# Kernel optimization log

Measured on AMD Instinct MI355X. Metric: run time of the kernel, lower is better.

## Reference

```python
"""Two-layer hybrid streaming-encoder trunk with Hymba-style meta tokens.

Input  x: (BATCH, SEQ, D_MODEL) float32. Output: (BATCH, SEQ, D_MODEL).
16 learned meta tokens are prepended (total length L = SEQ + 16), pass through
every layer and are dropped before the output. Frames are grouped in chunks of
CHUNK positions; the meta tokens form their own leading partial chunk.
Layer 0 (even): pre-RMSNorm -> one combined input projection split into a
  Conformer convolution group (GLU -> causal depthwise conv w=31 -> LayerNorm ->
  swish) and a multi-scale trailing-pool group (windows 2/4/8/16, mean minus
  self, per-group linear map, per-channel scale); the two outputs are
  concatenated into one output projection; residual add.
Layer 1 (odd): pre-RMSNorm -> chunk-causal gated linear attention (GLA, low-rank
  forget gate, per-head RMSNorm, swish output gate) -> output projection;
  residual add.
Every layer: pre-RMSNorm -> squared-ReLU MLP (4*D_MODEL) -> residual add.
Final RMSNorm.
"""
import jax, jax.numpy as jnp
from jax import lax
import numpy as np

D_MODEL = 1024
BATCH = 4
SEQ = 4096
DEPTH = 2

CHUNK = 64
N_META = 16
D_FF = 4 * D_MODEL
EPS = 1e-5

CONV_DIM = D_MODEL // 2
CONV_WIDTH = 31
POOL_DIM = D_MODEL // 2
POOL_WINDOWS = (2, 4, 8, 16)
POOL_GROUP = POOL_DIM // len(POOL_WINDOWS)
EVEN_IN = 2 * CONV_DIM + POOL_DIM
EVEN_MIX = CONV_DIM + POOL_DIM

GLA_HEADS = 4
GLA_DK = D_MODEL // 2
GLA_DV = D_MODEL
GLA_HK = GLA_DK // GLA_HEADS
GLA_HV = GLA_DV // GLA_HEADS
GLA_GATE_RANK = 16
GLA_GATE_NORM = 16.0
ODD_IN = 2 * GLA_DK + 2 * GLA_DV + GLA_GATE_RANK

N_EVEN = (DEPTH + 1) // 2
N_ODD = DEPTH // 2


def rms_norm(x, g):
    xf = x.astype(jnp.float32)
    y = xf * lax.rsqrt(jnp.mean(xf * xf, axis=-1, keepdims=True) + EPS)
    return (y * g.astype(jnp.float32)).astype(x.dtype)


def layer_norm(x, g, b):
    xf = x.astype(jnp.float32)
    mu = jnp.mean(xf, axis=-1, keepdims=True)
    xc = xf - mu
    y = xc * lax.rsqrt(jnp.mean(xc * xc, axis=-1, keepdims=True) + EPS)
    return (y * g.astype(jnp.float32) + b.astype(jnp.float32)).astype(x.dtype)


def causal_depthwise_conv(u, w, b):
    c = u.shape[-1]
    lhs = jnp.pad(u, ((0, 0), (CONV_WIDTH - 1, 0), (0, 0)))
    out = lax.conv_general_dilated(
        lhs, w[:, None, :].astype(u.dtype), window_strides=(1,), padding="VALID",
        dimension_numbers=("NWC", "WIO", "NWC"), feature_group_count=c)
    return out + b.astype(u.dtype)


def trailing_mean_minus_self(u, window):
    L = u.shape[1]
    uf = u.astype(jnp.float32)
    csum = jnp.cumsum(uf, axis=1)
    cpad = jnp.pad(csum, ((0, 0), (1, 0), (0, 0)))
    lower = jnp.pad(cpad[:, :L - window + 1], ((0, 0), (window - 1, 0), (0, 0)))
    count = jnp.minimum(jnp.arange(L) + 1, window).astype(jnp.float32)[None, :, None]
    return ((csum - lower) / count - uf).astype(u.dtype)


def conv_pool_mixer(h, w_in, conv_w, conv_b, ln_g, ln_b, pool_w, pool_scale, w_out):
    bsz, L, _ = h.shape
    z = h @ w_in
    a_in, p_in = z[..., :2 * CONV_DIM], z[..., 2 * CONV_DIM:]
    a = a_in[..., :CONV_DIM] * jax.nn.sigmoid(a_in[..., CONV_DIM:])
    a = causal_depthwise_conv(a, conv_w, conv_b)
    a = jax.nn.silu(layer_norm(a, ln_g, ln_b))
    groups = [trailing_mean_minus_self(p_in[..., i * POOL_GROUP:(i + 1) * POOL_GROUP], w)
              for i, w in enumerate(POOL_WINDOWS)]
    p = jnp.stack(groups, axis=2)
    p = jnp.einsum("blgc,gcd->blgd", p, pool_w).reshape(bsz, L, POOL_DIM) * pool_scale
    return jnp.concatenate([a, p], axis=-1) @ w_out


def gla_mixer(h, w_in, gate_w2, gate_b, head_g, w_out):
    bsz, L, _ = h.shape
    z = h @ w_in
    split_at = np.cumsum([GLA_DK, GLA_DK, GLA_DV, GLA_DV]).tolist()
    q, k, v, g, r = jnp.split(z, split_at, axis=-1)
    log_a = jax.nn.log_sigmoid((r @ gate_w2 + gate_b).astype(jnp.float32)) / GLA_GATE_NORM
    pad = (-L) % CHUNK
    n_chunks = (L + pad) // CHUNK

    def to_chunks(t, hd):
        t = jnp.pad(t.astype(jnp.float32), ((0, 0), (pad, 0), (0, 0)))
        return t.reshape(bsz, n_chunks, CHUNK, GLA_HEADS, hd).transpose(1, 0, 3, 2, 4)

    qc = to_chunks(q * (GLA_HK ** -0.5), GLA_HK)
    kc = to_chunks(k, GLA_HK)
    vc = to_chunks(v, GLA_HV)
    lac = to_chunks(log_a, GLA_HK)
    cum = jnp.cumsum(lac, axis=3)
    total = cum[:, :, :, -1]
    k_dec = kc * jnp.exp(total[:, :, :, None, :] - cum)

    def step(state, inp):
        q_i, k_i, v_i, tot_i = inp
        state = jnp.exp(tot_i)[..., None] * state + jnp.einsum("bhck,bhcv->bhkv", k_i, v_i)
        o_i = jnp.einsum("bhck,bhkv->bhcv", q_i, state)
        return state, o_i

    s0 = jnp.zeros((bsz, GLA_HEADS, GLA_HK, GLA_HV), jnp.float32)
    _, o = lax.scan(step, s0, (qc, k_dec, vc, total))
    o = o.transpose(1, 0, 3, 2, 4).reshape(bsz, n_chunks * CHUNK, GLA_HEADS, GLA_HV)[:, pad:]
    o = rms_norm(o, head_g).reshape(bsz, L, GLA_DV)
    o = o * jax.nn.silu(g.astype(jnp.float32))
    return o.astype(h.dtype) @ w_out


def squared_relu_mlp(u, w1, w2):
    a = jax.nn.relu(u @ w1)
    return (a * a) @ w2


def setup_inputs(seed: int = 0) -> dict:
    key = jax.random.key(seed)
    ks = jax.random.split(key, 21)
    f32 = jnp.float32
    nrm = lambda k, shape, scale: jax.random.normal(k, shape, f32) * scale
    return {
        "x": nrm(ks[0], (BATCH, SEQ, D_MODEL), 1.0),
        "meta_tokens": nrm(ks[1], (N_META, D_MODEL), 1.0),
        "mix_norm_g": 1.0 + nrm(ks[2], (DEPTH, D_MODEL), 0.02),
        "ffn_norm_g": 1.0 + nrm(ks[3], (DEPTH, D_MODEL), 0.02),
        "ffn_w1": nrm(ks[4], (DEPTH, D_MODEL, D_FF), D_MODEL ** -0.5),
        "ffn_w2": nrm(ks[5], (DEPTH, D_FF, D_MODEL), D_FF ** -0.5),
        "cp_w_in": nrm(ks[6], (N_EVEN, D_MODEL, EVEN_IN), D_MODEL ** -0.5),
        "cp_conv_w": nrm(ks[7], (N_EVEN, CONV_WIDTH, CONV_DIM), CONV_WIDTH ** -0.5),
        "cp_conv_b": nrm(ks[8], (N_EVEN, CONV_DIM), 0.02),
        "cp_ln_g": 1.0 + nrm(ks[9], (N_EVEN, CONV_DIM), 0.02),
        "cp_ln_b": nrm(ks[10], (N_EVEN, CONV_DIM), 0.02),
        "cp_pool_w": nrm(ks[11], (N_EVEN, len(POOL_WINDOWS), POOL_GROUP, POOL_GROUP), POOL_GROUP ** -0.5),
        "cp_pool_scale": 1.0 + nrm(ks[12], (N_EVEN, POOL_DIM), 0.02),
        "cp_w_out": nrm(ks[13], (N_EVEN, EVEN_MIX, D_MODEL), EVEN_MIX ** -0.5),
        "gla_w_in": nrm(ks[14], (N_ODD, D_MODEL, ODD_IN), D_MODEL ** -0.5),
        "gla_gate_w2": nrm(ks[15], (N_ODD, GLA_GATE_RANK, GLA_DK), GLA_GATE_RANK ** -0.5),
        "gla_gate_b": nrm(ks[16], (N_ODD, GLA_DK), 0.02),
        "gla_head_g": 1.0 + nrm(ks[17], (N_ODD, GLA_HV), 0.02),
        "gla_w_out": nrm(ks[18], (N_ODD, GLA_DV, D_MODEL), GLA_DV ** -0.5),
        "final_norm_g": 1.0 + nrm(ks[19], (D_MODEL,), 0.02),
    }


def reference(x, meta_tokens, mix_norm_g, ffn_norm_g, ffn_w1, ffn_w2, cp_w_in, cp_conv_w,
              cp_conv_b, cp_ln_g, cp_ln_b, cp_pool_w, cp_pool_scale, cp_w_out, gla_w_in,
              gla_gate_w2, gla_gate_b, gla_head_g, gla_w_out, final_norm_g):
    bsz = x.shape[0]
    meta = jnp.broadcast_to(meta_tokens[None].astype(x.dtype), (bsz, N_META, D_MODEL))
    h = jnp.concatenate([meta, x], axis=1)
    for i in range(DEPTH):
        j = i // 2
        u = rms_norm(h, mix_norm_g[i])
        if i % 2 == 0:
            h = h + conv_pool_mixer(u, cp_w_in[j], cp_conv_w[j], cp_conv_b[j], cp_ln_g[j],
                                    cp_ln_b[j], cp_pool_w[j], cp_pool_scale[j], cp_w_out[j])
        else:
            h = h + gla_mixer(u, gla_w_in[j], gla_gate_w2[j], gla_gate_b[j], gla_head_g[j],
                              gla_w_out[j])
        u = rms_norm(h, ffn_norm_g[i])
        h = h + squared_relu_mlp(u, ffn_w1[i], ffn_w2[i])
    return rms_norm(h[:, N_META:], final_norm_g)
```

## Files before the change

kernel.hip:

```cpp
#include <hip/hip_runtime.h>
#include <cstdio>
#include <cstdint>

#define LAS __attribute__((address_space(3)))
typedef unsigned short bf16;
typedef short bf16x8 __attribute__((ext_vector_type(8)));
typedef short bf16x4 __attribute__((ext_vector_type(4)));
typedef float f32x4 __attribute__((ext_vector_type(4)));
typedef float f32x2 __attribute__((ext_vector_type(2)));
typedef unsigned u32x4 __attribute__((ext_vector_type(4)));
typedef unsigned u32x2 __attribute__((ext_vector_type(2)));
typedef __bf16 bf16x2_t __attribute__((ext_vector_type(2)));

constexpr int NB = 4, SEQ = 4096, D = 1024, FF = 4096, M = NB * SEQ, NMETA = 16;
constexpr int ZN0 = 1536;
constexpr int GN = 3072, GNR = 3088;
constexpr int NCH = SEQ / 64;
constexpr float EPS = 1e-5f;
constexpr int NTHREADS = 512, NWAVES = 8;

constexpr size_t MiB = 1u << 20;
constexpr size_t WS_CTL = 0, CTL_ZERO_BYTES = 1 * MiB;
constexpr size_t WS_SSQ = 1 * MiB;
constexpr size_t WS_R = 2 * MiB;
// ... 8 lines not shown
constexpr size_t WS_Q = WS_S, WS_K = WS_S + 16 * MiB, WS_V = WS_S + 32 * MiB, WS_G = WS_S + 64 * MiB;
constexpr size_t WS_KDT = WS_S + 96 * MiB, WS_VT = WS_S + 112 * MiB;
constexpr size_t WS_O = WS_V;
constexpr size_t WS_END = WS_S + 144 * MiB;
static_assert(WS_END <= 256 * MiB, "workspace map");
constexpr size_t MT_HM = 0;
constexpr size_t MT_HBM = 64 * 1024;
constexpr size_t MT_ZM = 96 * 1024;
constexpr size_t MT_MIXM = 144 * 1024;
constexpr size_t MT_AM = 176 * 1024;
constexpr size_t MT_KM = 304 * 1024;
constexpr size_t MT_VM = 320 * 1024;
constexpr size_t MT_RM = 352 * 1024;
constexpr size_t MT_SSQM = 356 * 1024;
constexpr size_t MT_KDTM = 384 * 1024;
constexpr size_t MT_VTM = 448 * 1024;
static_assert(MT_VTM + 128 * 1024 <= MiB, "meta map");

constexpr int LDS_BYTES = 147456;

__device__ __forceinline__ float bf2f(bf16 b) { return __uint_as_float((unsigned)b << 16); }
__device__ __forceinline__ unsigned cvtpk(float lo, float hi) { f32x2 v = {lo, hi}; bf16x2_t b = __builtin_convertvector(v, bf16x2_t); return __builtin_bit_cast(unsigned, b); }
__device__ __forceinline__ bf16 f2bf(float f) { return (bf16)(cvtpk(f, 0.f) & 0xffffu); }
__device__ __forceinline__ float wave_sum(float v) {
#pragma unroll
    for (int o = 1; o < 64; o <<= 1) v += __shfl_xor(v, o);
    return v;
}
__device__ __forceinline__ float sigmoidf_(float x) { return __builtin_amdgcn_rcpf(1.0f + __expf(-x)); }
__device__ __forceinline__ float siluf_(float x) { return x * sigmoidf_(x); }
__device__ __forceinline__ float logsigmoidf_(float x) { return fminf(x, 0.f) - log1pf(__expf(-fabsf(x))); }
__host__ __device__ __forceinline__ int perm32(int rho) { const int n = rho >> 4, i = rho & 15; return 8 * (i >> 2) + 4 * n + (i & 3); }

struct Args { const float* in[20]; float* out; unsigned char* ws; int ph_lo, ph_hi; };

struct Ctx {
    const float* in[20]; float* out; unsigned char* ws;
    LAS unsigned char* lds;
    int tid, lane, wave, G, bid;
    __device__ __forceinline__ bf16* wsb(size_t off) const { return (bf16*)(ws + off); }
    __device__ __forceinline__ float* wsf(size_t off) const { return (float*)(ws + off); }
};

__device__ __forceinline__ void p0_transpose_item(const float* W, int K, int N, bf16* WT, const float* ksc, int qcols, float qsc, LAS float* scr, int item, int lane) {
    const int nblk = (N + 31) / 32, kb = item / nblk, nb = item % nblk, k0 = 64 * kb, n0 = 32 * nb;
    const bool nok = (n0 + (lane & 31)) < N;
#pragma unroll 8
    for (int i = 0; i < 32; ++i) { const int kk = 2 * i + (lane >> 5); float v = nok ? W[(size_t)(k0 + kk) * N + n0 + (lane & 31)] : 0.f; if (ksc) v *= ksc[k0 + kk]; scr[kk * 33 + (lane & 31)] = v; }
    asm volatile("s_waitcnt lgkmcnt(0)" ::: "memory");
    const int c = lane & 7;
#pragma unroll
    for (int j = 0; j < 4; ++j) { const int n = (lane >> 3) + 8 * j; const LAS float* s = scr + (8 * c) * 33 + n; const float sc = (n0 + n) < qcols ? qsc : 1.0f;
        u32x4 o; o.x = cvtpk(s[0 * 33] * sc, s[1 * 33] * sc); o.y = cvtpk(s[2 * 33] * sc, s[3 * 33] * sc); o.z = cvtpk(s[4 * 33] * sc, s[5 * 33] * sc); o.w = cvtpk(s[6 * 33] * sc, s[7 * 33] * sc);
        if (n0 + n < N) *(u32x4*)(WT + (size_t)(n0 + n) * K + k0 + 8 * c) = o; }
    asm volatile("s_waitcnt lgkmcnt(0)" ::: "memory");
}
__device__ __forceinline__ void p0_fold_item(const float* pw, const float* psc, const float* wo, bf16* WT, int item, int lane) {
    const int g = item >> 9, cb = (item >> 6) & 7, nb = item & 63, fr = lane & 15, fq = lane >> 4;
    const float* pa = pw + ((size_t)g * 128 + cb * 16 + fr) * 128 + fq;
    const float* sc = psc + g * 128 + fq;
    const float* pb = wo + ((size_t)(512 + g * 128 + fq)) * D + nb * 16 + fr;
    f32x4 acc = {0.f, 0.f, 0.f, 0.f};
#pragma unroll 8
    for (int db = 0; db < 32; ++db) { const float a = pa[4 * db] * sc[4 * db]; const float b = pb[(size_t)(4 * db) * D]; acc = __builtin_amdgcn_mfma_f32_16x16x4f32(a, b, acc, 0, 0, 0); }
    u32x2 o; o.x = cvtpk(acc[0], acc[1]); o.y = cvtpk(acc[2], acc[3]);
    *(u32x2*)(WT + (size_t)(nb * 16 + fr) * D + 512 + g * 128 + cb * 16 + 4 * fq) = o;
}
// ... 369 lines not shown
#pragma unroll
                for (int j = 0; j < 31; ++j) y = fmaf(w[j], win[i + j], y);
                Y[i * 512 + c] = y; }
            __syncthreads();
#pragma unroll
            for (int rr = 0; rr < 4; ++rr) {
                const int i = F.wave * 4 + rr; const int t = t0s + i;
                const f32x4 y0 = *(const LAS f32x4*)(Y + i * 512 + 8 * F.lane), y1 = *(const LAS f32x4*)(Y + i * 512 + 8 * F.lane + 4);
                const float mean = wave_sum((y0.x + y0.y) + (y0.z + y0.w) + (y1.x + y1.y) + (y1.z + y1.w)) * (1.0f / 512.0f);
                const f32x4 d0 = y0 - mean, d1 = y1 - mean;
                const float var = wave_sum((d0.x * d0.x + d0.y * d0.y) + (d0.z * d0.z + d0.w * d0.w) + (d1.x * d1.x + d1.y * d1.y) + (d1.z * d1.z + d1.w * d1.w)) * (1.0f / 512.0f);
                const float rstd = rsqrtf(var + EPS);
                const f32x4 g0 = *(const f32x4*)(lng + 8 * F.lane), g1 = *(const f32x4*)(lng + 8 * F.lane + 4), b0 = *(const f32x4*)(lnb + 8 * F.lane), b1 = *(const f32x4*)(lnb + 8 * F.lane + 4);
                f32x4 o0, o1;
#pragma unroll
                for (int e = 0; e < 4; ++e) { o0[e] = siluf_(d0[e] * rstd * g0[e] + b0[e]); o1[e] = siluf_(d1[e] * rstd * g1[e] + b1[e]); }
                u32x4 wv; wv.x = cvtpk(o0[0], o0[1]); wv.y = cvtpk(o0[2], o0[3]); wv.z = cvtpk(o1[0], o1[1]); wv.w = cvtpk(o1[2], o1[3]);
                const bool st = meta_unit ? (t < 0) : true;
                bf16* orow = t >= 0 ? MIX0 + ((size_t)b * SEQ + t) * D : MIXM + (size_t)(t + NMETA) * D;
                if (st) *(u32x4*)(orow + 8 * F.lane) = wv;
            }
            {
                bf16* mixrow0 = t0s >= 0 ? MIX0 + ((size_t)b * SEQ + t0s) * D : MIXM + (size_t)(t0s + NMETA) * D;
                if (g == 0) pool_block<2>(F, pw, t0s, c, mixrow0, meta_unit);
                else if (g == 1) pool_block<4>(F, pw, t0s, c, mixrow0, meta_unit);
                else if (g == 2) pool_block<8>(F, pw, t0s, c, mixrow0, meta_unit);
                else pool_block<16>(F, pw, t0s, c, mixrow0, meta_unit);
            }
            __syncthreads();
        }
    }
}

__device__ __forceinline__ void phase_prep(const Ctx& F) {
    const int kc = F.tid;
    const float* w2p = F.in[15]; float w2[16];
#pragma unroll
    for (int j = 0; j < 16; ++j) w2[j] = w2p[j * 512 + kc];
    const float gb = F.in[16][kc];
    LAS float* rl = (LAS float*)F.lds;
    for (int un = F.bid; un < 257; un += F.G) {
        const bool meta_unit = un == 256; const int nv = meta_unit ? 16 : 64;
        const size_t row0 = meta_unit ? 0 : (size_t)un * 64;
        const float* Rp = meta_unit ? F.wsf(WS_META + MT_RM) : F.wsf(WS_R) + row0 * 16;
        const bf16* Kp = meta_unit ? F.wsb(WS_META + MT_KM) : F.wsb(WS_K) + row0 * 512;
        const bf16* Vp = meta_unit ? F.wsb(WS_META + MT_VM) : F.wsb(WS_V) + row0 * 1024;
        bf16* KDT = meta_unit ? F.wsb(WS_META + MT_KDTM) : F.wsb(WS_KDT) + (size_t)un * 512 * 64;
        bf16* VT = meta_unit ? F.wsb(WS_META + MT_VTM) : F.wsb(WS_VT) + (size_t)un * 1024 * 64;
        __syncthreads();
        for (int i = F.tid; i < nv * 16; i += NTHREADS) rl[i] = Rp[i];
        __syncthreads();
        float cum[64]; float run = 0.f;
#pragma unroll
        for (int cc = 0; cc < 64; ++cc) {
            if (cc < nv) { float pre = gb;
#pragma unroll
                for (int j4 = 0; j4 < 4; ++j4) { const f32x4 r4 = *(const LAS f32x4*)(rl + cc * 16 + 4 * j4); pre = fmaf(r4.x, w2[4 * j4], pre); pre = fmaf(r4.y, w2[4 * j4 + 1], pre); pre = fmaf(r4.z, w2[4 * j4 + 2], pre); pre = fmaf(r4.w, w2[4 * j4 + 3], pre); }
                run += logsigmoidf_(pre) * (1.0f / 16.0f); }
            cum[cc] = run;
        }
        const float tot = run;
        if (!meta_unit) F.wsf(WS_DTOT)[(size_t)un * 512 + kc] = __expf(tot);
        float kd[64];
#pragma unroll
        for (int cc = 0; cc < 64; ++cc) kd[cc] = cc < nv ? bf2f(Kp[(size_t)cc * 512 + kc]) * __expf(tot - cum[cc]) : 0.f;
#pragma unroll
        for (int q8 = 0; q8 < 8; ++q8) { u32x4 o; o.x = cvtpk(kd[8 * q8], kd[8 * q8 + 1]); o.y = cvtpk(kd[8 * q8 + 2], kd[8 * q8 + 3]); o.z = cvtpk(kd[8 * q8 + 4], kd[8 * q8 + 5]); o.w = cvtpk(kd[8 * q8 + 6], kd[8 * q8 + 7]);
            *(u32x4*)(KDT + (size_t)kc * 64 + 8 * q8) = o; }
#pragma unroll
        for (int h2 = 0; h2 < 2; ++h2) { const int vv = kc + 512 * h2; unsigned short tv[64];
#pragma unroll
            for (int cc = 0; cc < 64; ++cc) tv[cc] = cc < nv ? Vp[(size_t)cc * 1024 + vv] : (unsigned short)0;
#pragma unroll
            for (int q8 = 0; q8 < 8; ++q8) { u32x4 o; o.x = tv[8 * q8] | ((unsigned)tv[8 * q8 + 1] << 16); o.y = tv[8 * q8 + 2] | ((unsigned)tv[8 * q8 + 3] << 16); o.z = tv[8 * q8 + 4] | ((unsigned)tv[8 * q8 + 5] << 16); o.w = tv[8 * q8 + 6] | ((unsigned)tv[8 * q8 + 7] << 16);
                *(u32x4*)(VT + (size_t)vv * 64 + 8 * q8) = o; } }
    }
}

struct ScanLd { bf16x8 ka0, ka1, vb0, vb1; bf16x4 q[4]; f32x4 d; };
__device__ __forceinline__ void scan_load(ScanLd& L, const bf16* kdt_row, const bf16* vt_row, const bf16* qp, const float* dp, bool real, int fq) {
    L.ka0 = *(const bf16x8*)(kdt_row + 8 * fq); L.ka1 = *(const bf16x8*)(kdt_row + 32 + 8 * fq);
    L.vb0 = *(const bf16x8*)(vt_row + 8 * fq); L.vb1 = *(const bf16x8*)(vt_row + 32 + 8 * fq);
    if (real) {
#pragma unroll
        for (int ct = 0; ct < 4; ++ct) L.q[ct] = *(const bf16x4*)(qp + (size_t)(ct * 16) * 512);
        L.d = *(const f32x4*)dp;
    } else {
#pragma unroll
        for (int ct = 0; ct < 4; ++ct) L.q[ct] = (bf16x4){0, 0, 0, 0};
        L.d = (f32x4){0.f, 0.f, 0.f, 0.f};
    }
}
__device__ __forceinline__ void phase_scan(const Ctx& F) {
    const int fr = F.lane & 15, fq = F.lane >> 4, w = F.wave;
    constexpr int PSTR = 68;
    LAS float* part = (LAS float*)F.lds;
    for (int un = F.bid; un < 256; un += F.G) {
        const int b = un >> 6, h = (un >> 4) & 3, vs = un & 15;
        const int krow = h * 128 + 16 * w + fr;
        const int vrow = h * 256 + vs * 16 + fr;
        const bf16* KDTM = F.wsb(WS_META + MT_KDTM); const bf16* VTM = F.wsb(WS_META + MT_VTM);
        const bf16* KDT = F.wsb(WS_KDT) + (size_t)b * NCH * 512 * 64; const bf16* VT = F.wsb(WS_VT) + (size_t)b * NCH * 1024 * 64;
        const bf16* Qb = F.wsb(WS_Q) + (size_t)b * SEQ * 512 + h * 128 + 16 * w + 4 * fq;
        const float* DT = F.wsf(WS_DTOT) + (size_t)b * NCH * 512 + h * 128 + 16 * w + 4 * fq;
        bf16* Ob = F.wsb(WS_O) + (size_t)b * SEQ * D + h * 256 + vs * 16;
        f32x4 S = {0.f, 0.f, 0.f, 0.f};
        ScanLd cur, nxt;
        scan_load(cur, KDTM + (size_t)krow * 64, VTM + (size_t)vrow * 64, nullptr, nullptr, false, fq);
        for (int st = 0; st <= NCH; ++st) {
            if (st < NCH) { const int n = st;
                scan_load(nxt, KDT + ((size_t)n * 512 + krow) * 64, VT + ((size_t)n * 1024 + vrow) * 64, Qb + (size_t)(n * 64 + fr) * 512, DT + (size_t)n * 512, true, fq); }
            S = S * cur.d;
            S = __builtin_amdgcn_mfma_f32_16x16x32_bf16(cur.ka0, cur.vb0, S, 0, 0, 0);
            S = __builtin_amdgcn_mfma_f32_16x16x32_bf16(cur.ka1, cur.vb1, S, 0, 0, 0);
            if (st > 0) {
                const int n = st - 1; const int pb = st & 1;
                u32x2 sb2; sb2.x = cvtpk(S[0], S[1]); sb2.y = cvtpk(S[2], S[3]); const bf16x4 sb = __builtin_bit_cast(bf16x4, sb2);
                LAS float* pw = part + ((size_t)(pb * 8 + w) * 16 + fr) * PSTR + 4 * fq;
#pragma unroll
                for (int ct = 0; ct < 4; ++ct) { const f32x4 o = __builtin_amdgcn_mfma_f32_16x16x16bf16_1k(cur.q[ct], sb, (f32x4){0.f, 0.f, 0.f, 0.f}, 0, 0, 0);
                    *(LAS f32x4*)(pw + ct * 16) = o; }
                __syncthreads();
                const int c = F.tid >> 3, v2 = (F.tid & 7) * 2; float s0 = 0.f, s1 = 0.f;
#pragma unroll
                for (int ww = 0; ww < 8; ++ww) { const LAS float* pr = part + ((size_t)(pb * 8 + ww) * 16 + v2) * PSTR + c; s0 += pr[0]; s1 += pr[PSTR]; }
                *(unsigned*)(Ob + (size_t)(n * 64 + c) * D + v2) = cvtpk(s0, s1);
            }
            cur = nxt;
        }
        __syncthreads();
    }
}

__device__ __forceinline__ void phase_gate(const Ctx& F) {
    const float* hg = F.in[17]; const f32x4 g4 = *(const f32x4*)(hg + 4 * F.lane);
    bf16* O = F.wsb(WS_O); const bf16* Gt = F.wsb(WS_G);
    const int gw = F.bid * NWAVES + F.wave, NGW = F.G * NWAVES;
    for (int it = gw; it < M * 4; it += NGW) {
        const size_t off = (size_t)it * 256 + 4 * F.lane;
        const u32x2 ov = *(const u32x2*)(O + off), gv = *(const u32x2*)(Gt + off);
        const float o0 = __uint_as_float(ov.x << 16), o1 = __uint_as_float(ov.x & 0xffff0000u), o2 = __uint_as_float(ov.y << 16), o3 = __uint_as_float(ov.y & 0xffff0000u);
        const float x0 = __uint_as_float(gv.x << 16), x1 = __uint_as_float(gv.x & 0xffff0000u), x2 = __uint_as_float(gv.y << 16), x3 = __uint_as_float(gv.y & 0xffff0000u);
        const float rs = rsqrtf(wave_sum((o0 * o0 + o1 * o1) + (o2 * o2 + o3 * o3)) * (1.0f / 256.0f) + EPS);
        u32x2 r; r.x = cvtpk(o0 * rs * g4.x * siluf_(x0), o1 * rs * g4.y * siluf_(x1)); r.y = cvtpk(o2 * rs * g4.z * siluf_(x2), o3 * rs * g4.w * siluf_(x3));
        *(u32x2*)(O + off) = r;
    }
}
__device__ __forceinline__ void phase_final(const Ctx& F) {
    const float* fg = F.in[19]; const float* ssq = F.wsf(WS_SSQ);
    const int gw = F.bid * NWAVES + F.wave, NGW = F.G * NWAVES;
    for (int m = gw; m < M; m += NGW) {
        float s = F.lane < 16 ? ssq[(size_t)m * 16 + F.lane] : 0.f; s = wave_sum(s);
        const float rs = rsqrtf(s * (1.0f / D) + EPS);
        f32x4* xr = (f32x4*)(F.out + (size_t)m * D) + F.lane;
#pragma unroll
        for (int j = 0; j < 4; ++j) { const f32x4 g = *((const f32x4*)fg + F.lane + 64 * j); f32x4 v = xr[64 * j]; v = v * rs * g; xr[64 * j] = v; }
    }
}
__device__ __forceinline__ void phase_r(const Ctx& F) {
    const bf16* Wr = F.wsb(WS_W_IN1) + (size_t)GN * D; const bf16* hb = F.wsb(WS_HB); const float* ssq = F.wsf(WS_SSQ); float* R = F.wsf(WS_R);
    const int gw = F.bid * NWAVES + F.wave, NGW = F.G * NWAVES;
    for (int t = gw; t < M / 16; t += NGW) {
        const int fr = F.lane & 15, fq = F.lane >> 4; const int row = t * 16 + fr;
        const f32x4 p = *(const f32x4*)(ssq + (size_t)row * 16 + 4 * fq); float s = (p.x + p.y) + (p.z + p.w); s += __shfl_xor(s, 16); s += __shfl_xor(s, 32);
        const float rs = rsqrtf(s * (1.0f / D) + EPS);
        const f32x4 acc = skinny_task(hb + (size_t)t * 16 * D, D, Wr, D, D, F.lane) * rs;
        *(f32x4*)(R + (size_t)row * 16 + 4 * fq) = acc;
    }
}
__device__ __forceinline__ void meta_in1(const Ctx& F) {
    const bf16* hbm = F.wsb(WS_META + MT_HBM); const float* ssqm = F.wsf(WS_META + MT_SSQM); const bf16* Wt = F.wsb(WS_W_IN1);
    for (int t = meta_task_id(F); t < (GNR - 512) / 16; t += F.G * NWAVES) {
        const int n0 = 512 + t * 16; if (n0 >= 2048 && n0 < GN) continue;
        const int fr = F.lane & 15, fq = F.lane >> 4;
        const float rs = meta_rs(ssqm, F.lane); const f32x4 acc = skinny_task(hbm, D, Wt + (size_t)n0 * D, D, D, F.lane) * rs;
        u32x2 o; o.x = cvtpk(acc[0], acc[1]); o.y = cvtpk(acc[2], acc[3]);
        if (n0 < 1024) *(u32x2*)(F.wsb(WS_META + MT_KM) + (size_t)fr * 512 + (n0 - 512) + 4 * fq) = o;
        else if (n0 < 2048) *(u32x2*)(F.wsb(WS_META + MT_VM) + (size_t)fr * 1024 + (n0 - 1024) + 4 * fq) = o;
        else *(f32x4*)(F.wsf(WS_META + MT_RM) + fr * 16 + 4 * fq) = acc;
    }
}


constexpr int CW_BAR = 4096;
constexpr int LDSCTL_OFF = 131072, MISC_OFF = LDSCTL_OFF + 320;
#define XB_TMO      128
#define XB_XCNT(j)  (256  + 64 * (j))
#define XB_XSUB(j)  (1280 + 64 * (j))
#define XB_XGEN(j)  (2304 + 64 * (j))
#define XB_TOP      3328
#define XB_TOPGEN   3392
#define XCD_BAR_WORDS 3456
#define XB_SPIN_CAP (1u << 18)
__device__ __forceinline__ unsigned xb_ld(unsigned* p)              { return __hip_atomic_load(p, __ATOMIC_RELAXED, __HIP_MEMORY_SCOPE_AGENT); }
__device__ __forceinline__ unsigned xb_add(unsigned* p, unsigned v) { return __hip_atomic_fetch_add(p, v, __ATOMIC_RELAXED, __HIP_MEMORY_SCOPE_AGENT); }
__device__ __forceinline__ unsigned xb_xcc_id() { return (unsigned)__builtin_amdgcn_s_getreg((3 << 11) | 20) & 0xFu; }
#define XB_SPIN(cond, bar) do { unsigned _sp = 0; while (cond) { __builtin_amdgcn_s_sleep(1); \
    if ((++_sp & 255u) == 0u) { if (xb_ld(&(bar)[XB_TMO])) break; if (_sp > XB_SPIN_CAP) { atomicAdd(&(bar)[XB_TMO], 1u); break; } } } } while (0)
struct XcdBarrier { unsigned* bar; unsigned x; volatile LAS unsigned* st; };
__device__ __forceinline__ XcdBarrier xcd_barrier_post(unsigned* bar, volatile LAS unsigned* st) {
    XcdBarrier b; b.bar = bar; b.x = xb_xcc_id(); b.st = st;
    if (threadIdx.x == 0) (void)xb_add(&bar[XB_XCNT(b.x)], 1u);
    return b;
}
__device__ __forceinline__ void xcd_barrier_complete(unsigned* bar, unsigned x, unsigned& nloc, unsigned& nx) {
    const unsigned G = gridDim.x * gridDim.y * gridDim.z;
    unsigned sum, cnt, mine, sp = 0u;
    for (;;) {
        sum = 0u; cnt = 0u; mine = 0u;
#pragma unroll
        for (unsigned j = 0; j < 16; ++j) { const unsigned c = xb_ld(&bar[XB_XCNT(j)]); sum += c; cnt += (c > 0u) ? 1u : 0u; mine = (j == x) ? c : mine; }
        if (sum == G) break;
        __builtin_amdgcn_s_sleep(1);
        if ((++sp & 255u) == 0u) { if (xb_ld(&bar[XB_TMO])) break; if (sp > XB_SPIN_CAP) { atomicAdd(&bar[XB_TMO], 1u); break; } }
    }
    nloc = mine > 0u ? mine : 1u; nx = cnt > 0u ? cnt : 1u;
}
__device__ __forceinline__ void xcd_barrier(const XcdBarrier& b) {
// ... 8 lines not shown
        const unsigned gen = old / nloc;
        if (old + 1u == (gen + 1u) * nloc) {
            __builtin_amdgcn_fence(__ATOMIC_RELEASE, "agent");
            asm volatile("s_waitcnt vmcnt(0)" ::: "memory");
            const unsigned og = xb_add(&bar[XB_TOP], 1u);
            const unsigned tg = og / nx;
            if (og + 1u == (tg + 1u) * nx) xb_add(&bar[XB_TOPGEN], 1u);
            else XB_SPIN(xb_ld(&bar[XB_TOPGEN]) == tg, bar);
            __builtin_amdgcn_fence(__ATOMIC_ACQUIRE, "agent");
            xb_add(&bar[XB_XGEN(b.x)], 1u);
            asm volatile("s_waitcnt vmcnt(0)" ::: "memory");
        } else {
            XB_SPIN(xb_ld(&bar[XB_XGEN(b.x)]) == gen, bar);
            __builtin_amdgcn_fence(__ATOMIC_ACQUIRE, "agent");
            asm volatile("s_waitcnt vmcnt(0)" ::: "memory");
        }
    }
    __syncthreads();
}

constexpr int N_PHASES = 14;
__global__ void __launch_bounds__(NTHREADS, 2) fwd_kernel(Args args) {
    extern __shared__ __attribute__((aligned(16))) unsigned char lds_raw[];
    Ctx F;
#pragma unroll
    for (int i = 0; i < 20; ++i) F.in[i] = args.in[i];
    F.out = args.out; F.ws = args.ws; F.lds = (LAS unsigned char*)lds_raw;
    F.tid = threadIdx.x; F.lane = F.tid & 63; F.wave = __builtin_amdgcn_readfirstlane(F.tid >> 6); F.G = gridDim.x; F.bid = blockIdx.x;
    const int lo = args.ph_lo, hi = args.ph_hi;
    for (int u = F.tid; u < (LDS_BYTES - LDSCTL_OFF) / 4; u += NTHREADS) ((LAS unsigned*)(F.lds + LDSCTL_OFF))[u] = 0u;
    __syncthreads();
    XcdBarrier bar = xcd_barrier_post((unsigned*)(F.ws + WS_CTL) + CW_BAR, (volatile LAS unsigned*)(F.lds + MISC_OFF) + 8);
#define IN(k) (lo <= (k) && (k) < hi)
#define SEAM(k) do { if (IN(k) && IN((k) + 1)) xcd_barrier(bar); } while (0)
    if (IN(0)) phase_prologue(F);
    SEAM(0);
    if (IN(1)) {
        meta_scale_gemm<0>(F, F.wsb(WS_W_IN0), ZN0, D, F.wsb(WS_META + MT_ZM));
        EpiBf16S<0, 0> E{F.wsf(WS_SSQ), F.wsb(WS_Z0), ZN0, nullptr, nullptr, nullptr, nullptr};
        gemm_run(F, F.wsb(WS_HB), F.wsb(WS_W_IN0), M, ZN0, D, E);
    }
    SEAM(1);
    if (IN(2)) phase_convpool(F);
    SEAM(2);
    if (IN(3)) {
        meta_resid_gemm(F, F.wsb(WS_META + MT_MIXM), D, F.wsb(WS_W_OUT0), F.in[1]);
        EpiResid E{F.in[0], F.out, F.wsb(WS_HB), F.wsf(WS_SSQ)};
        gemm_run(F, F.wsb(WS_MIX0), F.wsb(WS_W_OUT0), M, D, D, E);
    }
    SEAM(3);
    if (IN(4)) {
        meta_scale_gemm<1>(F, F.wsb(WS_W1_0), FF, D, F.wsb(WS_META + MT_AM));
        EpiBf16S<1, 0> E{F.wsf(WS_SSQ), F.wsb(WS_A), FF, nullptr, nullptr, nullptr, nullptr};
        gemm_run(F, F.wsb(WS_HB), F.wsb(WS_W1_0), M, FF, D, E);
    }
    SEAM(4);
    if (IN(5)) {
        meta_resid_gemm(F, F.wsb(WS_META + MT_AM), FF, F.wsb(WS_W2_0), F.wsf(WS_META + MT_HM));
        EpiResid E{F.out, F.out, F.wsb(WS_HB), F.wsf(WS_SSQ)};
        gemm_run(F, F.wsb(WS_A), F.wsb(WS_W2_0), M, D, FF, E);
    }
    SEAM(5);
    if (IN(6)) {
        meta_in1(F);
        phase_r(F);
        EpiBf16S<0, 1> E{F.wsf(WS_SSQ), nullptr, 0, F.wsb(WS_Q), F.wsb(WS_K), F.wsb(WS_V), F.wsb(WS_G)};
        gemm_run(F, F.wsb(WS_HB), F.wsb(WS_W_IN1), M, GN, D, E);
    }
    SEAM(6);
    if (IN(7)) phase_prep(F);
    SEAM(7);
    if (IN(8)) phase_scan(F);
    SEAM(8);
    if (IN(9)) phase_gate(F);
    SEAM(9);
    if (IN(10)) {
        EpiResid E{F.out, F.out, F.wsb(WS_HB), F.wsf(WS_SSQ)};
        gemm_run(F, F.wsb(WS_O), F.wsb(WS_W_OUT1), M, D, D, E);
    }
    SEAM(10);
    if (IN(11)) {
        EpiBf16S<1, 0> E{F.wsf(WS_SSQ), F.wsb(WS_A), FF, nullptr, nullptr, nullptr, nullptr};
        gemm_run(F, F.wsb(WS_HB), F.wsb(WS_W1_1), M, FF, D, E);
    }
    SEAM(11);
    if (IN(12)) {
        EpiResid E{F.out, F.out, F.wsb(WS_HB), F.wsf(WS_SSQ)};
        gemm_run(F, F.wsb(WS_A), F.wsb(WS_W2_1), M, D, FF, E);
    }
    SEAM(12);
    if (IN(13)) phase_final(F);
#undef IN
#undef SEAM
}

extern "C" void kernel_launch(void* const* d_in, const int* in_sizes, int n_in, void* d_out, int out_size, void* d_ws, size_t ws_size, hipStream_t stream) {
    static int grid = 0;
    if (grid == 0) {
        if (n_in != 20 || in_sizes[0] != M * D || out_size != M * D || ws_size < WS_END) { fprintf(stderr, "kernel_launch: unexpected shapes (n_in %d, in0 %d, out %d, ws %zu)\n", n_in, n_in > 0 ? in_sizes[0] : -1, out_size, ws_size); grid = -1; return; }
        int dev = 0, cus = 0, per_cu = 0;
        (void)hipGetDevice(&dev); (void)hipDeviceGetAttribute(&cus, hipDeviceAttributeMultiprocessorCount, dev);
        (void)hipFuncSetAttribute((const void*)fwd_kernel, hipFuncAttributeMaxDynamicSharedMemorySize, LDS_BYTES);
        (void)hipOccupancyMaxActiveBlocksPerMultiprocessor(&per_cu, (const void*)fwd_kernel, NTHREADS, LDS_BYTES);
        (void)hipGetLastError();
        if (per_cu < 1) per_cu = 1;
        grid = cus * (per_cu < 1 ? per_cu : 1);
    }
    if (grid < 0) return;
    (void)hipMemsetAsync((char*)d_ws + WS_CTL, 0, CTL_ZERO_BYTES, stream);
    Args a{};
    for (int i = 0; i < 20; ++i) a.in[i] = (const float*)d_in[i];
    a.out = (float*)d_out; a.ws = (unsigned char*)d_ws;
#if defined(MK_PER_PHASE)
    for (int p = 0; p < N_PHASES; ++p) { a.ph_lo = p; a.ph_hi = p + 1; hipLaunchKernelGGL(fwd_kernel, dim3(grid), dim3(NTHREADS), LDS_BYTES, stream, a); }
#else
    a.ph_lo = 0; a.ph_hi = N_PHASES; hipLaunchKernelGGL(fwd_kernel, dim3(grid), dim3(NTHREADS), LDS_BYTES, stream, a);
#endif
}
```

Before: 1.275 ms.

## Rework GLA prep to scale K in place and stage scan tiles via LDS transpose

The prep phase no longer writes transposed KDT/VT copies. It now computes the decayed K scaling with two thread halves, each summing half the chunk's log-sigmoid gates through LDS, and writes the scaled K back in place in row-major form. The scan phase then loads K, Q and V rows directly with a four-deep register prefetch, stores them to swizzled LDS double buffers, and uses ds_read_tr16 transposed LDS reads to build the MFMA operands. Work units are remapped so that each XCD handles particular batch/head pairs. This removes the V transpose traffic and the extra KDT/VT workspace, at the cost of more LDS traffic, barriers and register pressure in the scan. Unused probe plumbing for repeating a phase is also added.

```diff
diff --git a/kernel.hip b/kernel.hip
--- a/kernel.hip
+++ b/kernel.hip
@@ -64,7 +64,7 @@
 __device__ __forceinline__ float logsigmoidf_(float x) { return fminf(x, 0.f) - log1pf(__expf(-fabsf(x))); }
 __host__ __device__ __forceinline__ int perm32(int rho) { const int n = rho >> 4, i = rho & 15; return 8 * (i >> 2) + 4 * n + (i & 3); }
 
-struct Args { const float* in[20]; float* out; unsigned char* ws; int ph_lo, ph_hi; };
+struct Args { const float* in[20]; float* out; unsigned char* ws; int ph_lo, ph_hi, probe_phase, probe_reps; };
 
 struct Ctx {
     const float* in[20]; float* out; unsigned char* ws;
@@ -500,107 +500,131 @@
     }
 }
 
+__device__ __forceinline__ float logsig_fast(float x) { return fminf(x, 0.f) - 0.6931471805599453f * __log2f(1.0f + __expf(-fabsf(x))); }
 __device__ __forceinline__ void phase_prep(const Ctx& F) {
-    const int kc = F.tid;
-    const float* w2p = F.in[15]; float w2[16];
-#pragma unroll
-    for (int j = 0; j < 16; ++j) w2[j] = w2p[j * 512 + kc];
-    const float gb = F.in[16][kc];
+    const int p = F.tid & 255, hh = F.tid >> 8;
+    const float* w2p = F.in[15]; f32x2 w2[16];
+#pragma unroll
+    for (int j = 0; j < 16; ++j) w2[j] = *(const f32x2*)(w2p + j * 512 + 2 * p);
+    const f32x2 gb = *(const f32x2*)(F.in[16] + 2 * p);
     LAS float* rl = (LAS float*)F.lds;
+    LAS float* th = (LAS float*)(F.lds + 4096);
+    LAS float* lat = (LAS float*)(F.lds + 8192);
     for (int un = F.bid; un < 257; un += F.G) {
         const bool meta_unit = un == 256; const int nv = meta_unit ? 16 : 64;
         const size_t row0 = meta_unit ? 0 : (size_t)un * 64;
         const float* Rp = meta_unit ? F.wsf(WS_META + MT_RM) : F.wsf(WS_R) + row0 * 16;
-        const bf16* Kp = meta_unit ? F.wsb(WS_META + MT_KM) : F.wsb(WS_K) + row0 * 512;
-        const bf16* Vp = meta_unit ? F.wsb(WS_META + MT_VM) : F.wsb(WS_V) + row0 * 1024;
-        bf16* KDT = meta_unit ? F.wsb(WS_META + MT_KDTM) : F.wsb(WS_KDT) + (size_t)un * 512 * 64;
-        bf16* VT = meta_unit ? F.wsb(WS_META + MT_VTM) : F.wsb(WS_VT) + (size_t)un * 1024 * 64;
+        bf16* Kp = (meta_unit ? F.wsb(WS_META + MT_KM) : F.wsb(WS_K) + row0 * 512) + 2 * p;
         __syncthreads();
         for (int i = F.tid; i < nv * 16; i += NTHREADS) rl[i] = Rp[i];
         __syncthreads();
-        float cum[64]; float run = 0.f;
-#pragma unroll
-        for (int cc = 0; cc < 64; ++cc) {
-            if (cc < nv) { float pre = gb;
-#pragma unroll
-                for (int j4 = 0; j4 < 4; ++j4) { const f32x4 r4 = *(const LAS f32x4*)(rl + cc * 16 + 4 * j4); pre = fmaf(r4.x, w2[4 * j4], pre); pre = fmaf(r4.y, w2[4 * j4 + 1], pre); pre = fmaf(r4.z, w2[4 * j4 + 2], pre); pre = fmaf(r4.w, w2[4 * j4 + 3], pre); }
-                run += logsigmoidf_(pre) * (1.0f / 16.0f); }
-            cum[cc] = run;
-        }
-        const float tot = run;
-        if (!meta_unit) F.wsf(WS_DTOT)[(size_t)un * 512 + kc] = __expf(tot);
-        float kd[64];
-#pragma unroll
-        for (int cc = 0; cc < 64; ++cc) kd[cc] = cc < nv ? bf2f(Kp[(size_t)cc * 512 + kc]) * __expf(tot - cum[cc]) : 0.f;
-#pragma unroll
-        for (int q8 = 0; q8 < 8; ++q8) { u32x4 o; o.x = cvtpk(kd[8 * q8], kd[8 * q8 + 1]); o.y = cvtpk(kd[8 * q8 + 2], kd[8 * q8 + 3]); o.z = cvtpk(kd[8 * q8 + 4], kd[8 * q8 + 5]); o.w = cvtpk(kd[8 * q8 + 6], kd[8 * q8 + 7]);
-            *(u32x4*)(KDT + (size_t)kc * 64 + 8 * q8) = o; }
-#pragma unroll
-        for (int h2 = 0; h2 < 2; ++h2) { const int vv = kc + 512 * h2; unsigned short tv[64];
-#pragma unroll
-            for (int cc = 0; cc < 64; ++cc) tv[cc] = cc < nv ? Vp[(size_t)cc * 1024 + vv] : (unsigned short)0;
-#pragma unroll
-            for (int q8 = 0; q8 < 8; ++q8) { u32x4 o; o.x = tv[8 * q8] | ((unsigned)tv[8 * q8 + 1] << 16); o.y = tv[8 * q8 + 2] | ((unsigned)tv[8 * q8 + 3] << 16); o.z = tv[8 * q8 + 4] | ((unsigned)tv[8 * q8 + 5] << 16); o.w = tv[8 * q8 + 6] | ((unsigned)tv[8 * q8 + 7] << 16);
-                *(u32x4*)(VT + (size_t)vv * 64 + 8 * q8) = o; } }
-    }
-}
-
-struct ScanLd { bf16x8 ka0, ka1, vb0, vb1; bf16x4 q[4]; f32x4 d; };
-__device__ __forceinline__ void scan_load(ScanLd& L, const bf16* kdt_row, const bf16* vt_row, const bf16* qp, const float* dp, bool real, int fq) {
-    L.ka0 = *(const bf16x8*)(kdt_row + 8 * fq); L.ka1 = *(const bf16x8*)(kdt_row + 32 + 8 * fq);
-    L.vb0 = *(const bf16x8*)(vt_row + 8 * fq); L.vb1 = *(const bf16x8*)(vt_row + 32 + 8 * fq);
-    if (real) {
-#pragma unroll
-        for (int ct = 0; ct < 4; ++ct) L.q[ct] = *(const bf16x4*)(qp + (size_t)(ct * 16) * 512);
-        L.d = *(const f32x4*)dp;
-    } else {
-#pragma unroll
-        for (int ct = 0; ct < 4; ++ct) L.q[ct] = (bf16x4){0, 0, 0, 0};
-        L.d = (f32x4){0.f, 0.f, 0.f, 0.f};
-    }
-}
+        float ra = 0.f, rb = 0.f;
+#pragma unroll 2
+        for (int cc = 0; cc < 32; ++cc) { const int c = 32 * hh + cc; f32x2 la = {0.f, 0.f};
+            if (c < nv) { float pa = gb.x, pb = gb.y;
+#pragma unroll
+                for (int j4 = 0; j4 < 4; ++j4) { const f32x4 r4 = *(const LAS f32x4*)(rl + c * 16 + 4 * j4);
+#pragma unroll
+                    for (int e = 0; e < 4; ++e) { pa = fmaf(r4[e], w2[4 * j4 + e].x, pa); pb = fmaf(r4[e], w2[4 * j4 + e].y, pb); } }
+                la.x = logsig_fast(pa) * (1.0f / 16.0f); la.y = logsig_fast(pb) * (1.0f / 16.0f); }
+            ra += la.x; rb += la.y; *(LAS f32x2*)(lat + c * 512 + 2 * p) = la; }
+        th[hh * 512 + 2 * p] = ra; th[hh * 512 + 2 * p + 1] = rb;
+        __syncthreads();
+        const float t0a = th[2 * p], t0b = th[2 * p + 1], t1a = th[512 + 2 * p], t1b = th[512 + 2 * p + 1];
+        const float tota = t0a + t1a, totb = t0b + t1b;
+        float resta = hh ? t1a : tota, restb = hh ? t1b : totb;
+        if (!meta_unit && hh == 0) *(f32x2*)(F.wsf(WS_DTOT) + (size_t)un * 512 + 2 * p) = (f32x2){__expf(tota), __expf(totb)};
+#pragma unroll 8
+        for (int cc = 0; cc < 32; ++cc) { const int c = 32 * hh + cc;
+            if (c < nv) { const unsigned kr = *(const unsigned*)(Kp + (size_t)c * 512); const f32x2 la = *(const LAS f32x2*)(lat + c * 512 + 2 * p);
+                resta -= la.x; restb -= la.y;
+                *(unsigned*)(Kp + (size_t)c * 512) = cvtpk(__uint_as_float(kr << 16) * __expf(resta), __uint_as_float(kr & 0xffff0000u) * __expf(restb)); } }
+    }
+}
+
+typedef short v4i16_t __attribute__((ext_vector_type(4)));
+__device__ __forceinline__ bf16x4 lds_tr16(const LAS unsigned char* p) { return __builtin_bit_cast(bf16x4, __builtin_amdgcn_ds_read_tr16_b64_v4i16((LAS v4i16_t*)p)); }
+__device__ __forceinline__ unsigned swz_b(unsigned row) { return ((row & 3u) << 2) | ((row >> 2) & 3u); }
+__device__ __forceinline__ unsigned off_b(unsigned row, unsigned ch) { return 256u * row + 16u * (ch ^ swz_b(row)); }
+constexpr int SC_KD = 0, SC_Q = 32768, SC_V = 65536, SC_PART = 69632, SC_PSTR = 68;
+static_assert(SC_PART + 2 * 8 * 16 * SC_PSTR * 4 <= 146944, "scan LDS map");
+struct ScanRegs { u32x4 kd[2], q[2], v; f32x4 d; };
 __device__ __forceinline__ void phase_scan(const Ctx& F) {
-    const int fr = F.lane & 15, fq = F.lane >> 4, w = F.wave;
-    constexpr int PSTR = 68;
-    LAS float* part = (LAS float*)F.lds;
+    const int fr = F.lane & 15, fq = F.lane >> 4, w = F.wave, tid = F.tid;
+    LAS unsigned char* lds = F.lds;
+    LAS float* part = (LAS float*)(lds + SC_PART);
+    const unsigned q_ = (unsigned)(F.lane & 15) >> 2, p_ = (unsigned)F.lane & 3u;
+    unsigned tra[2][2], trv[2][2];
+#pragma unroll
+    for (int ks = 0; ks < 2; ++ks)
+#pragma unroll
+        for (int t = 0; t < 2; ++t) { const unsigned row = 32u * ks + 8u * fq + 4u * t + q_; tra[ks][t] = off_b(row, 2u * w + (p_ >> 1)) + 8u * (p_ & 1u); trv[ks][t] = row * 32u + 8u * p_; }
+    const unsigned qch_ = 2u * w + ((unsigned)fq >> 1), qlo_ = 8u * ((unsigned)fq & 1u);
+    const unsigned qoff0 = off_b(fr, qch_) + qlo_, qoff1 = off_b(16u + fr, qch_) + qlo_, qoff2 = off_b(32u + fr, qch_) + qlo_, qoff3 = off_b(48u + fr, qch_) + qlo_;
+    unsigned grow[2], gch[2];
+#pragma unroll
+    for (int i = 0; i < 2; ++i) { const unsigned id = tid + 512u * i, row = id >> 4, chp = id & 15u; grow[i] = row; gch[i] = chp ^ swz_b(row); }
+    const bool vth = tid < 128; const unsigned vrow = ((unsigned)tid & 127u) >> 1, vch = (unsigned)tid & 1u;
     for (int un = F.bid; un < 256; un += F.G) {
-        const int b = un >> 6, h = (un >> 4) & 3, vs = un & 15;
-        const int krow = h * 128 + 16 * w + fr;
-        const int vrow = h * 256 + vs * 16 + fr;
-        const bf16* KDTM = F.wsb(WS_META + MT_KDTM); const bf16* VTM = F.wsb(WS_META + MT_VTM);
-        const bf16* KDT = F.wsb(WS_KDT) + (size_t)b * NCH * 512 * 64; const bf16* VT = F.wsb(WS_VT) + (size_t)b * NCH * 1024 * 64;
-        const bf16* Qb = F.wsb(WS_Q) + (size_t)b * SEQ * 512 + h * 128 + 16 * w + 4 * fq;
+        const int xcd = un & 7, idx = un >> 3, pair = xcd * 2 + (idx >> 4), vs = idx & 15, b = pair >> 2, h = pair & 3;
+        const bf16* Kb = F.wsb(WS_K) + (size_t)b * SEQ * 512 + h * 128;
+        const bf16* Qb = F.wsb(WS_Q) + (size_t)b * SEQ * 512 + h * 128;
+        const bf16* Vb = F.wsb(WS_V) + (size_t)b * SEQ * D + h * 256 + vs * 16;
         const float* DT = F.wsf(WS_DTOT) + (size_t)b * NCH * 512 + h * 128 + 16 * w + 4 * fq;
         bf16* Ob = F.wsb(WS_O) + (size_t)b * SEQ * D + h * 256 + vs * 16;
         f32x4 S = {0.f, 0.f, 0.f, 0.f};
-        ScanLd cur, nxt;
-        scan_load(cur, KDTM + (size_t)krow * 64, VTM + (size_t)vrow * 64, nullptr, nullptr, false, fq);
-        for (int st = 0; st <= NCH; ++st) {
-            if (st < NCH) { const int n = st;
-                scan_load(nxt, KDT + ((size_t)n * 512 + krow) * 64, VT + ((size_t)n * 1024 + vrow) * 64, Qb + (size_t)(n * 64 + fr) * 512, DT + (size_t)n * 512, true, fq); }
-            S = S * cur.d;
-            S = __builtin_amdgcn_mfma_f32_16x16x32_bf16(cur.ka0, cur.vb0, S, 0, 0, 0);
-            S = __builtin_amdgcn_mfma_f32_16x16x32_bf16(cur.ka1, cur.vb1, S, 0, 0, 0);
-            if (st > 0) {
-                const int n = st - 1; const int pb = st & 1;
-                u32x2 sb2; sb2.x = cvtpk(S[0], S[1]); sb2.y = cvtpk(S[2], S[3]); const bf16x4 sb = __builtin_bit_cast(bf16x4, sb2);
-                LAS float* pw = part + ((size_t)(pb * 8 + w) * 16 + fr) * PSTR + 4 * fq;
-#pragma unroll
-                for (int ct = 0; ct < 4; ++ct) { const f32x4 o = __builtin_amdgcn_mfma_f32_16x16x16bf16_1k(cur.q[ct], sb, (f32x4){0.f, 0.f, 0.f, 0.f}, 0, 0, 0);
-                    *(LAS f32x4*)(pw + ct * 16) = o; }
-                __syncthreads();
-                const int c = F.tid >> 3, v2 = (F.tid & 7) * 2; float s0 = 0.f, s1 = 0.f;
-#pragma unroll
-                for (int ww = 0; ww < 8; ++ww) { const LAS float* pr = part + ((size_t)(pb * 8 + ww) * 16 + v2) * PSTR + c; s0 += pr[0]; s1 += pr[PSTR]; }
-                *(unsigned*)(Ob + (size_t)(n * 64 + c) * D + v2) = cvtpk(s0, s1);
-            }
-            cur = nxt;
+        ScanRegs R0, R1, R2, R3;
+#define SC_LOAD(R, n) do { const size_t t0_ = (size_t)(n) * 64; \
+            _Pragma("unroll") for (int i = 0; i < 2; ++i) { (R).kd[i] = *(const u32x4*)(Kb + (t0_ + grow[i]) * 512 + gch[i] * 8); (R).q[i] = *(const u32x4*)(Qb + (t0_ + grow[i]) * 512 + gch[i] * 8); } \
+            (R).v = *(const u32x4*)(Vb + (t0_ + vrow) * D + vch * 8); \
+            (R).d = *(const f32x4*)(DT + (size_t)(n) * 512); } while (0)
+#define SC_WRITE(R, buf) do { \
+            _Pragma("unroll") for (int i = 0; i < 2; ++i) { *(LAS u32x4*)(lds + SC_KD + (buf) * 16384 + 16 * (tid + 512 * i)) = (R).kd[i]; *(LAS u32x4*)(lds + SC_Q + (buf) * 16384 + 16 * (tid + 512 * i)) = (R).q[i]; } \
+            if (vth) *(LAS u32x4*)(lds + SC_V + (buf) * 2048 + 16 * tid) = (R).v; } while (0)
+#define SC_UPDATE(buf) do { \
+            const LAS unsigned char* kt_ = lds + SC_KD + (buf) * 16384; const LAS unsigned char* vt_ = lds + SC_V + (buf) * 2048; \
+            const bf16x4 a00 = lds_tr16(kt_ + tra[0][0]), a01 = lds_tr16(kt_ + tra[0][1]), a10 = lds_tr16(kt_ + tra[1][0]), a11 = lds_tr16(kt_ + tra[1][1]); \
+            const bf16x4 b00 = lds_tr16(vt_ + trv[0][0]), b01 = lds_tr16(vt_ + trv[0][1]), b10 = lds_tr16(vt_ + trv[1][0]), b11 = lds_tr16(vt_ + trv[1][1]); \
+            const bf16x8 a0 = __builtin_shufflevector(a00, a01, 0, 1, 2, 3, 4, 5, 6, 7), a1 = __builtin_shufflevector(a10, a11, 0, 1, 2, 3, 4, 5, 6, 7); \
+            const bf16x8 b0 = __builtin_shufflevector(b00, b01, 0, 1, 2, 3, 4, 5, 6, 7), b1 = __builtin_shufflevector(b10, b11, 0, 1, 2, 3, 4, 5, 6, 7); \
+            S = __builtin_amdgcn_mfma_f32_16x16x32_bf16(a0, b0, S, 0, 0, 0); S = __builtin_amdgcn_mfma_f32_16x16x32_bf16(a1, b1, S, 0, 0, 0); } while (0)
+        SC_LOAD(R0, 0); SC_LOAD(R1, 1); SC_LOAD(R2, 2); SC_LOAD(R3, 3);
+        {
+            const bf16* KM = F.wsb(WS_META + MT_KM) + h * 128; const bf16* VM = F.wsb(WS_META + MT_VM) + h * 256 + vs * 16;
+#pragma unroll
+            for (int i = 0; i < 2; ++i) { u32x4 z = {0u, 0u, 0u, 0u}; if (grow[i] < 16u) z = *(const u32x4*)(KM + (size_t)grow[i] * 512 + gch[i] * 8); *(LAS u32x4*)(lds + SC_KD + 16384 + 16 * (tid + 512 * i)) = z; }
+            if (vth) { u32x4 z = {0u, 0u, 0u, 0u}; if (vrow < 16u) z = *(const u32x4*)(VM + (size_t)vrow * D + vch * 8); *(LAS u32x4*)(lds + SC_V + 2048 + 16 * tid) = z; }
+            __syncthreads();
+            SC_UPDATE(1);
         }
+        SC_WRITE(R0, 0);
         __syncthreads();
-    }
-}
-
-__device__ __forceinline__ void phase_gate(const Ctx& F) {
+#define SC_STEP(R, RN, n) do { const int n_ = (n); const int buf_ = n_ & 1; \
+            const LAS unsigned char* qt_ = lds + SC_Q + buf_ * 16384; \
+            const bf16x4 qa0_ = *(const LAS bf16x4*)(qt_ + qoff0), qa1_ = *(const LAS bf16x4*)(qt_ + qoff1), qa2_ = *(const LAS bf16x4*)(qt_ + qoff2), qa3_ = *(const LAS bf16x4*)(qt_ + qoff3); \
+            S = S * (R).d; SC_UPDATE(buf_); \
+            { u32x2 sb2; sb2.x = cvtpk(S[0], S[1]); sb2.y = cvtpk(S[2], S[3]); const bf16x4 sb = __builtin_bit_cast(bf16x4, sb2); \
+              LAS float* pw = part + ((size_t)(buf_ * 8 + w) * 16 + fr) * SC_PSTR + 4 * fq; \
+              const f32x4 z4_ = {0.f, 0.f, 0.f, 0.f}; \
+              const f32x4 o0_ = __builtin_amdgcn_mfma_f32_16x16x16bf16_1k(qa0_, sb, z4_, 0, 0, 0), o1_ = __builtin_amdgcn_mfma_f32_16x16x16bf16_1k(qa1_, sb, z4_, 0, 0, 0); \
+              const f32x4 o2_ = __builtin_amdgcn_mfma_f32_16x16x16bf16_1k(qa2_, sb, z4_, 0, 0, 0), o3_ = __builtin_amdgcn_mfma_f32_16x16x16bf16_1k(qa3_, sb, z4_, 0, 0, 0); \
+              *(LAS f32x4*)(pw) = o0_; *(LAS f32x4*)(pw + 16) = o1_; *(LAS f32x4*)(pw + 32) = o2_; *(LAS f32x4*)(pw + 48) = o3_; } \
+            SC_WRITE(RN, buf_ ^ 1); \
+            SC_LOAD(R, (n_ + 4 < NCH ? n_ + 4 : NCH - 1)); \
+            __syncthreads(); \
+            { const int c = tid >> 3, v2 = (tid & 7) * 2; float s0 = 0.f, s1 = 0.f; \
+              _Pragma("unroll") for (int ww = 0; ww < 8; ++ww) { const LAS float* pr = part + ((size_t)(buf_ * 8 + ww) * 16 + v2) * SC_PSTR + c; s0 += pr[0]; s1 += pr[SC_PSTR]; } \
+              *(unsigned*)(Ob + (size_t)(n_ * 64 + c) * D + v2) = cvtpk(s0, s1); } } while (0)
+        for (int n0 = 0; n0 < NCH; n0 += 4) { SC_STEP(R0, R1, n0); SC_STEP(R1, R2, n0 + 1); SC_STEP(R2, R3, n0 + 2); SC_STEP(R3, R0, n0 + 3); }
+        __syncthreads();
+#undef SC_LOAD
+#undef SC_WRITE
+#undef SC_UPDATE
+#undef SC_STEP
+    }
+}
+
+__device__ __forceinline__ void phase_gate(const Ctx& F, bf16* Oout) {
     const float* hg = F.in[17]; const f32x4 g4 = *(const f32x4*)(hg + 4 * F.lane);
     bf16* O = F.wsb(WS_O); const bf16* Gt = F.wsb(WS_G);
     const int gw = F.bid * NWAVES + F.wave, NGW = F.G * NWAVES;
@@ -611,18 +635,18 @@
         const float x0 = __uint_as_float(gv.x << 16), x1 = __uint_as_float(gv.x & 0xffff0000u), x2 = __uint_as_float(gv.y << 16), x3 = __uint_as_float(gv.y & 0xffff0000u);
         const float rs = rsqrtf(wave_sum((o0 * o0 + o1 * o1) + (o2 * o2 + o3 * o3)) * (1.0f / 256.0f) + EPS);
         u32x2 r; r.x = cvtpk(o0 * rs * g4.x * siluf_(x0), o1 * rs * g4.y * siluf_(x1)); r.y = cvtpk(o2 * rs * g4.z * siluf_(x2), o3 * rs * g4.w * siluf_(x3));
-        *(u32x2*)(O + off) = r;
-    }
-}
-__device__ __forceinline__ void phase_final(const Ctx& F) {
+        *(u32x2*)(Oout + off) = r;
+    }
+}
+__device__ __forceinline__ void phase_final(const Ctx& F, float* dst) {
     const float* fg = F.in[19]; const float* ssq = F.wsf(WS_SSQ);
     const int gw = F.bid * NWAVES + F.wave, NGW = F.G * NWAVES;
     for (int m = gw; m < M; m += NGW) {
         float s = F.lane < 16 ? ssq[(size_t)m * 16 + F.lane] : 0.f; s = wave_sum(s);
         const float rs = rsqrtf(s * (1.0f / D) + EPS);
-        f32x4* xr = (f32x4*)(F.out + (size_t)m * D) + F.lane;
-#pragma unroll
-        for (int j = 0; j < 4; ++j) { const f32x4 g = *((const f32x4*)fg + F.lane + 64 * j); f32x4 v = xr[64 * j]; v = v * rs * g; xr[64 * j] = v; }
+        const f32x4* xr = (const f32x4*)(F.out + (size_t)m * D) + F.lane; f32x4* dr = (f32x4*)(dst + (size_t)m * D) + F.lane;
+#pragma unroll
+        for (int j = 0; j < 4; ++j) { const f32x4 g = *((const f32x4*)fg + F.lane + 64 * j); f32x4 v = xr[64 * j]; v = v * rs * g; dr[64 * j] = v; }
     }
 }
 __device__ __forceinline__ void phase_r(const Ctx& F) {
@@ -651,7 +675,7 @@
 
 
 constexpr int CW_BAR = 4096;
-constexpr int LDSCTL_OFF = 131072, MISC_OFF = LDSCTL_OFF + 320;
+constexpr int LDSCTL_OFF = LDS_BYTES - 512, MISC_OFF = LDSCTL_OFF + 320;
 #define XB_TMO      128
 #define XB_XCNT(j)  (256  + 64 * (j))
 #define XB_XSUB(j)  (1280 + 64 * (j))
@@ -726,6 +750,7 @@
     __syncthreads();
     XcdBarrier bar = xcd_barrier_post((unsigned*)(F.ws + WS_CTL) + CW_BAR, (volatile LAS unsigned*)(F.lds + MISC_OFF) + 8);
 #define IN(k) (lo <= (k) && (k) < hi)
+#define REP(k) for (int r_ = 0, n_ = (args.probe_phase == (k) ? args.probe_reps : 1); r_ < n_; ++r_)
 #define SEAM(k) do { if (IN(k) && IN((k) + 1)) xcd_barrier(bar); } while (0)
     if (IN(0)) phase_prologue(F);
     SEAM(0);
@@ -766,7 +791,7 @@
     SEAM(7);
     if (IN(8)) phase_scan(F);
     SEAM(8);
-    if (IN(9)) phase_gate(F);
+    if (IN(9)) phase_gate(F, F.wsb(WS_O));
     SEAM(9);
     if (IN(10)) {
         EpiResid E{F.out, F.out, F.wsb(WS_HB), F.wsf(WS_SSQ)};
@@ -783,7 +808,7 @@
         gemm_run(F, F.wsb(WS_A), F.wsb(WS_W2_1), M, D, FF, E);
     }
     SEAM(12);
-    if (IN(13)) phase_final(F);
+    if (IN(13)) phase_final(F, F.out);
 #undef IN
 #undef SEAM
 }
@@ -802,7 +827,14 @@
     }
     if (grid < 0) return;
     (void)hipMemsetAsync((char*)d_ws + WS_CTL, 0, CTL_ZERO_BYTES, stream);
+#ifndef PROBE_PHASE
+#define PROBE_PHASE -1
+#endif
+#ifndef PROBE_REPS
+#define PROBE_REPS 2
+#endif
     Args a{};
+    a.probe_phase = PROBE_PHASE; a.probe_reps = PROBE_REPS;
     for (int i = 0; i < 20; ++i) a.in[i] = (const float*)d_in[i];
     a.out = (float*)d_out; a.ws = (unsigned char*)d_ws;
 #if defined(MK_PER_PHASE)
```

Measured after the change: 1.142 ms. 10.4% less time.
